# Optimization experiments

Hardware: AMD Instinct MI355X
Metric: run time of the kernel (lower is better)

## Reference

```python
"""One inference step of a Hymba-style hybrid streaming encoder (DEPTH layers).

Each layer has one pre-RMSNorm mixer sub-layer. A single combined input projection
produces, from the normalised residual, columns partitioned between two parallel
head groups:
  group A (8 heads x 64): chunked attention over the own chunk + previous 8 chunks
           (CHUNK=64, 576-key band) with a learned per-head bias indexed by clipped
           relative distance (streaming Conformer / U2 style);
  group B (8 heads x 64): forgetting attention (FoX): softmax logits plus
           sum_{s<j<=t} log sigmoid(w_f.x_j + b_f), per-frame causal, no other
           positional encoding, swept in 128-query blocks.
Each group also gets a SiLU gate path of its own width (Mamba-style widening) that
multiplies the group output; both gated outputs are concatenated and sent through
one output projection, added to the residual. A final RMSNorm follows the stack.

Inputs:
  x_prompt      (BATCH, SEQ, D_MODEL)            first frames of new streams (pos 0..SEQ-1)
  x_sample      (DEC_BATCH, DEC_SEQ, D_MODEL)    next frames of running streams (pos PAST_LEN..)
  cache_a_k/v   (DEPTH, DEC_BATCH, LA, H_A, HEAD_DIM)  LA = min(8*CHUNK, PAST_LEN) newest rows
  cache_b_k/v   (DEPTH, DEC_BATCH, PAST_LEN, H_B, HEAD_DIM)
  cache_b_logf  (DEPTH, DEC_BATCH, PAST_LEN, H_B)   per-row, per-head log forget value
  weights: norm_gain (DEPTH,D), w_in (DEPTH,D,D_IN), b_forget (DEPTH,H_B),
           rel_bias (DEPTH,H_A,2*MAX_REL+1), w_out (DEPTH,D_MIX,D), final_gain (D,)
Output tuple:
  (y_prompt (BATCH,SEQ,D), y_sample (DEC_BATCH,DEC_SEQ,D),
   new_a_k_prompt, new_a_v_prompt (DEPTH,BATCH,min(8*CHUNK,SEQ),H_A,HEAD_DIM),
   new_b_k_prompt, new_b_v_prompt (DEPTH,BATCH,SEQ,H_B,HEAD_DIM),
   new_b_logf_prompt (DEPTH,BATCH,SEQ,H_B),
   new_a_k_sample, new_a_v_sample (DEPTH,DEC_BATCH,DEC_SEQ,H_A,HEAD_DIM),
   new_b_k_sample, new_b_v_sample (DEPTH,DEC_BATCH,DEC_SEQ,H_B,HEAD_DIM),
   new_b_logf_sample (DEPTH,DEC_BATCH,DEC_SEQ,H_B))
"""
import jax, jax.numpy as jnp
from jax import lax
import numpy as np


D_MODEL = 1024
BATCH = 32
SEQ = 2048
DEPTH = 1
DEC_BATCH = 8
DEC_SEQ = 32
PAST_LEN = 2048

CHUNK = 64
N_LEFT_CHUNKS = 8
LEFT_WINDOW = N_LEFT_CHUNKS * CHUNK
BAND = LEFT_WINDOW + CHUNK
HEAD_DIM = 64
D_MIX = D_MODEL
D_A = D_MIX // 2
D_B = D_MIX - D_A
H_A = D_A // HEAD_DIM
H_B = D_B // HEAD_DIM
MAX_REL = 128
N_REL = 2 * MAX_REL + 1
Q_BLOCK = 128
RMS_EPS = 1e-6
MASK_VALUE = -1e30
IN_SIZES = [D_A, D_A, D_A, D_A, D_B, D_B, D_B, D_B, H_B]
D_IN = sum(IN_SIZES)
IN_SPLITS = [int(s) for s in np.cumsum(IN_SIZES)[:-1]]


def rmsnorm(x, g):
    xf = x.astype(jnp.float32)
    y = xf * lax.rsqrt(jnp.mean(xf * xf, axis=-1, keepdims=True) + RMS_EPS)
    return (y * g.astype(jnp.float32)).astype(x.dtype)


def project(h, w_in, b_f):
    """Single combined input projection, columns partitioned among the head groups."""
    B, S, _ = h.shape
    z = jnp.einsum('bsd,de->bse', h, w_in)
    qa, ka, va, ga, qb, kb, vb, gb, zf = jnp.split(z, IN_SPLITS, axis=-1)
    heads_a = lambda t: t.reshape(B, S, H_A, HEAD_DIM)
    heads_b = lambda t: t.reshape(B, S, H_B, HEAD_DIM)
    logf = jax.nn.log_sigmoid(zf.astype(jnp.float32) + b_f.astype(jnp.float32))
    return heads_a(qa), heads_a(ka), heads_a(va), ga, heads_b(qb), heads_b(kb), heads_b(vb), gb, logf


def rel_bias_lookup(rel_bias, rel):
    idx = jnp.clip(rel, -MAX_REL, MAX_REL) + MAX_REL
    return rel_bias[:, idx].astype(jnp.float32)


def band_attend(q, k, v, bias, valid):
    s = jnp.einsum('bqhd,bkhd->bhqk', q, k).astype(jnp.float32) * (HEAD_DIM ** -0.5) + bias[None]
    s = jnp.where(valid[None, None], s, MASK_VALUE)
    p = jax.nn.softmax(s, axis=-1)
    return jnp.einsum('bhqk,bkhd->bqhd', p.astype(v.dtype), v)


def forget_attend(q, k, v, cq, ck, valid):
    s = jnp.einsum('bqhd,bkhd->bhqk', q, k).astype(jnp.float32) * (HEAD_DIM ** -0.5)
    s = s + jnp.transpose(cq, (0, 2, 1))[..., :, None] - jnp.transpose(ck, (0, 2, 1))[..., None, :]
    s = jnp.where(valid[None, None], s, MASK_VALUE)
    p = jax.nn.softmax(s, axis=-1)
    return jnp.einsum('bhqk,bkhd->bqhd', p.astype(v.dtype), v)


def chunk_attn_prompt(q, k, v, rel_bias):
    """Group A, no history: each chunk attends to its gathered 9-chunk key band."""
    B, S, H, D = q.shape
    nc = S // CHUNK
    pad = ((0, 0), (LEFT_WINDOW, 0), (0, 0), (0, 0))
    kp = jnp.pad(k, pad)
    vp = jnp.pad(v, pad)
    qc = jnp.swapaxes(q.reshape(B, nc, CHUNK, H, D), 0, 1)
    i = jnp.arange(CHUNK)[:, None]
    j = jnp.arange(BAND)[None, :]
    bias = rel_bias_lookup(rel_bias, i + LEFT_WINDOW - j)

    def one_chunk(args):
        n, qn = args
        kn = lax.dynamic_slice_in_dim(kp, n * CHUNK, BAND, axis=1)
        vn = lax.dynamic_slice_in_dim(vp, n * CHUNK, BAND, axis=1)
        valid = (n * CHUNK - LEFT_WINDOW + j) >= 0
        return band_attend(qn, kn, vn, bias, valid)

    out = lax.map(one_chunk, (jnp.arange(nc), qc))
    return jnp.swapaxes(out, 0, 1).reshape(B, S, H, D)


def chunk_attn_sample(q, k, v, cache_k, cache_v, rel_bias):
    """Group A, new chunk starting at PAST_LEN: reads cached band rows + own chunk."""
    T = q.shape[1]
    L = cache_k.shape[1]
    kc = jnp.concatenate([cache_k.astype(k.dtype), k], axis=1)
    vc = jnp.concatenate([cache_v.astype(v.dtype), v], axis=1)
    rel = jnp.arange(T)[:, None] + L - jnp.arange(L + T)[None, :]
    bias = rel_bias_lookup(rel_bias, rel)
    valid = jnp.ones((T, L + T), dtype=bool)
    return band_attend(q, kc, vc, bias, valid)


def forget_attn_prompt(q, k, v, logf):
    """Group B, no history: per-frame causal FoX attention in 128-query blocks."""
    B, S, H, D = q.shape
    nb = S // Q_BLOCK
    c = jnp.cumsum(logf, axis=1)
    qb = jnp.swapaxes(q.reshape(B, nb, Q_BLOCK, H, D), 0, 1)
    cb = jnp.swapaxes(c.reshape(B, nb, Q_BLOCK, H), 0, 1)
    kpos = jnp.arange(S)

    def one_block(args):
        n, qn, cn = args
        qpos = n * Q_BLOCK + jnp.arange(Q_BLOCK)
        valid = kpos[None, :] <= qpos[:, None]
        return forget_attend(qn, k, v, cn, c, valid)

    out = lax.map(one_block, (jnp.arange(nb), qb, cb))
    return jnp.swapaxes(out, 0, 1).reshape(B, S, H, D)


def forget_attn_sample(q, k, v, logf, cache_k, cache_v, cache_logf):
    """Group B with the full cached past (positions 0..PAST_LEN-1)."""
    T = q.shape[1]
    P = cache_k.shape[1]
    kc = jnp.concatenate([cache_k.astype(k.dtype), k], axis=1)
    vc = jnp.concatenate([cache_v.astype(v.dtype), v], axis=1)
    c = jnp.cumsum(jnp.concatenate([cache_logf.astype(jnp.float32), logf], axis=1), axis=1)
    cq = c[:, P:]
    valid = jnp.arange(P + T)[None, :] <= (P + jnp.arange(T))[:, None]
    return forget_attend(q, kc, vc, cq, c, valid)


def merge_out(oa, ga, ob, gb, w_out):
    B, S = oa.shape[:2]
    ya = oa.reshape(B, S, D_A) * jax.nn.silu(ga)
    yb = ob.reshape(B, S, D_B) * jax.nn.silu(gb)
    return jnp.einsum('bse,ed->bsd', jnp.concatenate([ya, yb], axis=-1), w_out)


def setup_inputs(seed: int = 0) -> dict:
    key = jax.random.key(seed)
    ks = jax.random.split(key, 16)
    la = min(LEFT_WINDOW, PAST_LEN)
    f32 = jnp.float32
    return {
        "x_prompt": jax.random.normal(ks[0], (BATCH, SEQ, D_MODEL), f32),
        "x_sample": jax.random.normal(ks[1], (DEC_BATCH, DEC_SEQ, D_MODEL), f32),
        "cache_a_k": jax.random.normal(ks[2], (DEPTH, DEC_BATCH, la, H_A, HEAD_DIM), f32),
        "cache_a_v": jax.random.normal(ks[3], (DEPTH, DEC_BATCH, la, H_A, HEAD_DIM), f32),
        "cache_b_k": jax.random.normal(ks[4], (DEPTH, DEC_BATCH, PAST_LEN, H_B, HEAD_DIM), f32),
        "cache_b_v": jax.random.normal(ks[5], (DEPTH, DEC_BATCH, PAST_LEN, H_B, HEAD_DIM), f32),
        "cache_b_logf": jax.nn.log_sigmoid(1.0 + 0.5 * jax.random.normal(ks[6], (DEPTH, DEC_BATCH, PAST_LEN, H_B), f32)),
        "norm_gain": 1.0 + 0.01 * jax.random.normal(ks[7], (DEPTH, D_MODEL), f32),
        "w_in": jax.random.normal(ks[8], (DEPTH, D_MODEL, D_IN), f32) * D_MODEL ** -0.5,
        "b_forget": 1.0 + 0.1 * jax.random.normal(ks[9], (DEPTH, H_B), f32),
        "rel_bias": 0.1 * jax.random.normal(ks[10], (DEPTH, H_A, N_REL), f32),
        "w_out": jax.random.normal(ks[11], (DEPTH, D_MIX, D_MODEL), f32) * D_MIX ** -0.5,
        "final_gain": 1.0 + 0.01 * jax.random.normal(ks[12], (D_MODEL,), f32),
    }


def reference(x_prompt, x_sample, cache_a_k, cache_a_v, cache_b_k, cache_b_v, cache_b_logf,
              norm_gain, w_in, b_forget, rel_bias, w_out, final_gain):
    xp = x_prompt
    xs = x_sample
    a_k_p, a_v_p, b_k_p, b_v_p, b_f_p = [], [], [], [], []
    a_k_s, a_v_s, b_k_s, b_v_s, b_f_s = [], [], [], [], []
    keep_a = min(LEFT_WINDOW, xp.shape[1])
    for l in range(DEPTH):
        hp = rmsnorm(xp, norm_gain[l])
        qa, ka, va, ga, qb, kb, vb, gb, logf = project(hp, w_in[l], b_forget[l])
        oa = chunk_attn_prompt(qa, ka, va, rel_bias[l])
        ob = forget_attn_prompt(qb, kb, vb, logf)
        xp = xp + merge_out(oa, ga, ob, gb, w_out[l])
        a_k_p.append(ka[:, -keep_a:])
        a_v_p.append(va[:, -keep_a:])
        b_k_p.append(kb)
        b_v_p.append(vb)
        b_f_p.append(logf)

        hs = rmsnorm(xs, norm_gain[l])
        qa, ka, va, ga, qb, kb, vb, gb, logf = project(hs, w_in[l], b_forget[l])
        oa = chunk_attn_sample(qa, ka, va, cache_a_k[l], cache_a_v[l], rel_bias[l])
        ob = forget_attn_sample(qb, kb, vb, logf, cache_b_k[l], cache_b_v[l], cache_b_logf[l])
        xs = xs + merge_out(oa, ga, ob, gb, w_out[l])
        a_k_s.append(ka)
        a_v_s.append(va)
        b_k_s.append(kb)
        b_v_s.append(vb)
        b_f_s.append(logf)

    y_prompt = rmsnorm(xp, final_gain)
    y_sample = rmsnorm(xs, final_gain)
    return (y_prompt, y_sample,
            jnp.stack(a_k_p), jnp.stack(a_v_p), jnp.stack(b_k_p), jnp.stack(b_v_p), jnp.stack(b_f_p),
            jnp.stack(a_k_s), jnp.stack(a_v_s), jnp.stack(b_k_s), jnp.stack(b_v_s), jnp.stack(b_f_s))
```

## Files before the change

### kernel.hip

```cpp
#include <hip/hip_runtime.h>
#include <hip/hip_cooperative_groups.h>
#include <cstdio>
#include <cstdint>
namespace cg = cooperative_groups;
namespace pg8 {
#define PG8_LAS __attribute__((address_space(3)))
typedef unsigned short bf16_t;
typedef short bf16x8 __attribute__((ext_vector_type(8)));
typedef float f32x4 __attribute__((ext_vector_type(4)));
typedef unsigned u32x4 __attribute__((ext_vector_type(4)));
constexpr int BM = 256, BK = 64, HALF = 128, HTB = HALF * BK * 2  , STAGE_BYTES = 8 * HTB, NXCD = 8, WGM = 8;

__host__ __device__ __forceinline__ int lds_byte(int r, int c) { const int st = (r >> 4) * 2 + (c >> 5), rr = r & 15, cc = c & 31, ob = rr * 64 + cc * 2; return st * 1024 + (ob ^ (((ob >> 9) & 1) << 5)); }
__host__ __device__ __forceinline__ void stage_rc(int b, int& R, int& C) { const int st = b / 1024, sb = b % 1024, swz = sb ^ (((sb >> 9) & 1) << 5); R = (st >> 1) * 16 + swz / 64; C = (st & 1) * 32 + (swz % 64) / 2; }
__host__ __device__ __forceinline__ int perm32(int rho) { const int n = rho >> 4, i = rho & 15; return 8 * (i >> 2) + 4 * n + (i & 3); }

struct Unit { int pm, pn; };
struct Gemm { const bf16_t* A; const bf16_t* Bt; int M, N, K; };

struct StaticOrder {
    int nM, nN, nwg, G, c;
    __host__ __device__ void init(int M, int N, int G_, int c_) { nM = M / BM; nN = N / BM; nwg = nM * nN; G = G_; c = c_; }
    __host__ __device__ bool next(int i, Unit& u) const {
        const long L = (long)i * G + c; if (L >= nwg) return false;
// ... 169 lines not shown
    const float* gain; const float* win; const float* bfg; const float* relb; const float* wout; const float* fgain;
    float* out; unsigned char* ws;
};

__device__ __forceinline__ float wave_sum(float v) {
#pragma unroll
    for (int o = 1; o < 64; o <<= 1) v += __shfl_xor(v, o);
    return v;
}
typedef float f32x2_t __attribute__((ext_vector_type(2))); typedef __bf16 bf16x2_t __attribute__((ext_vector_type(2)));
__device__ __forceinline__ unsigned pk2(float lo, float hi) { f32x2_t v = {lo, hi}; bf16x2_t b = __builtin_convertvector(v, bf16x2_t); return __builtin_bit_cast(unsigned, b); }
__device__ __forceinline__ float bf_lo(unsigned w) { return __uint_as_float(w << 16); }
__device__ __forceinline__ float bf_hi(unsigned w) { return __uint_as_float(w & 0xffff0000u); }

struct EpiProj {
    static constexpr bool PERM = true, AFTER_DRAIN = false;
    unsigned char* ws; float* out;
    __device__ __forceinline__ void operator()(const pg8::f32x4 (&acc)[2][2][4][2], const pg8::Unit& u, int wr, int wc, int fr, int fq) const {
        const int seg = u.pn >> 1, kind = seg & 3, grp = seg >> 2;
        const bool smp = (u.pm == MP / 256);
        const bool kv = (kind == 1 || kind == 2);
        const int colw = (u.pn & 1) * 256 + wc * 32 + 8 * fq;
        bf16_t* bbase = (bf16_t*)(ws + WS_SEG + (size_t)seg * SEG_STRIDE);
        int sL = 0, sP = 0;
        if (smp && kv) {
            if (grp == 0) { bbase = (bf16_t*)(ws + (kind == 1 ? WS_KAS : WS_VAS)); sL = LAS_LEN; sP = LAC; }
            else          { bbase = (bf16_t*)(ws + (kind == 1 ? WS_KBS : WS_VBS)); sL = LBS_LEN; sP = PAST; }
        }
        float* fdst = nullptr; unsigned frow0 = 0;
        if (kv) {
            if (smp) { fdst = out + (grp == 0 ? (kind == 1 ? O_AKS : O_AVS) : (kind == 1 ? O_BKS : O_BVS)); }
            else if (grp == 1) { fdst = out + (kind == 1 ? O_BKP : O_BVP); frow0 = (unsigned)u.pm * 256u; }
            else if ((u.pm & 7) >= 6) { fdst = out + (kind == 1 ? O_AKP : O_AVP); frow0 = (unsigned)(u.pm >> 3) * 512u + (unsigned)((u.pm & 7) - 6) * 256u; }
        }
        const int hd0 = (u.pn & 1) * 4 + (wc >> 1), dcol = (wc & 1) * 32 + 8 * fq;
        const unsigned bat = (unsigned)(u.pm >> 3), t0 = (unsigned)(u.pm & 7) * 256u;
#pragma unroll
        for (int ai = 0; ai < 2; ++ai)
#pragma unroll
            for (int m = 0; m < 4; ++m) {
                const int rt = ai * 128 + wr * 64 + m * 16 + fr;
#pragma unroll
                for (int bj = 0; bj < 2; ++bj) {
                    const unsigned head = (unsigned)(hd0 + 2 * bj);
                    const unsigned bidx = sL ? ((((unsigned)(rt >> 5) * 8u + head) * (unsigned)sL + (unsigned)(sP + (rt & 31))) * 64u + (unsigned)dcol)
                                             : (((bat * 8u + head) * 2048u + t0 + (unsigned)rt) * 64u + (unsigned)dcol);
                    pg8::f32x4 v0 = acc[ai][bj][m][0], v1 = acc[ai][bj][m][1];
                    if (fdst) { float* fp = fdst + ((frow0 + (unsigned)rt) * 512u + (unsigned)(colw + bj * 128)); *(pg8::f32x4*)fp = v0; *(pg8::f32x4*)(fp + 4) = v1; }
                    if (kind == 0) { v0 = v0 * QSCALE; v1 = v1 * QSCALE; }
                    else if (kind == 3) {
#pragma unroll
                        for (int e = 0; e < 4; ++e) {
                            v0[e] = v0[e] * __builtin_amdgcn_rcpf(1.0f + __builtin_amdgcn_exp2f(-LOG2E * v0[e]));
                            v1[e] = v1[e] * __builtin_amdgcn_rcpf(1.0f + __builtin_amdgcn_exp2f(-LOG2E * v1[e]));
                        }
                    }
                    pg8::u32x4 w; w.x = pk2(v0[0], v0[1]); w.y = pk2(v0[2], v0[3]); w.z = pk2(v1[0], v1[1]); w.w = pk2(v1[2], v1[3]);
                    *(pg8::u32x4*)(bbase + bidx) = w;
                }
            }
    }
};

struct EpiOut {
    static constexpr bool PERM = true, AFTER_DRAIN = false;
    bf16_t* mo;
    __device__ __forceinline__ void operator()(const pg8::f32x4 (&acc)[2][2][4][2], const pg8::Unit& u, int wr, int wc, int fr, int fq) const {
        const unsigned c0 = (unsigned)(u.pn * 256 + wc * 32 + 8 * fq);
#pragma unroll
        for (int ai = 0; ai < 2; ++ai)
#pragma unroll
            for (int m = 0; m < 4; ++m) {
                const unsigned grow = (unsigned)u.pm * 256u + (unsigned)(ai * 128 + wr * 64 + m * 16 + fr);
#pragma unroll
                for (int bj = 0; bj < 2; ++bj) {
                    const pg8::f32x4 v0 = acc[ai][bj][m][0], v1 = acc[ai][bj][m][1];
                    pg8::u32x4 w; w.x = pk2(v0[0], v0[1]); w.y = pk2(v0[2], v0[3]); w.z = pk2(v1[0], v1[1]); w.w = pk2(v1[2], v1[3]);
                    *(pg8::u32x4*)(mo + (grow * 1024u + c0 + (unsigned)(bj * 128))) = w;
                }
            }
    }
};

__device__ __forceinline__ void p0_transpose_item(const float* W, int ldw, int ncols, int K, bf16_t* WT, LAS float* scr, int item, int lane) {
    const int nblk = ncols / 32, kb = item / nblk, nb = item % nblk, k0 = 64 * kb, n0 = 32 * nb;
#pragma unroll 8
    for (int i = 0; i < 32; ++i) { const int kk = 2 * i + (lane >> 5); scr[kk * 33 + (lane & 31)] = W[(size_t)(k0 + kk) * ldw + n0 + (lane & 31)]; }
    asm volatile("s_waitcnt lgkmcnt(0)" ::: "memory");
    const int c = lane & 7;
#pragma unroll
    for (int j = 0; j < 4; ++j) { const int n = (lane >> 3) + 8 * j; const LAS float* s = scr + (8 * c) * 33 + n;
        u32x4 o; o.x = pk2(s[0 * 33], s[1 * 33]); o.y = pk2(s[2 * 33], s[3 * 33]); o.z = pk2(s[4 * 33], s[5 * 33]); o.w = pk2(s[6 * 33], s[7 * 33]);
        *(u32x4*)(WT + (size_t)(n0 + n) * K + k0 + 8 * c) = o; }
    asm volatile("s_waitcnt lgkmcnt(0)" ::: "memory");
}

__device__ __forceinline__ void conv_chunk(const float* src, bf16_t* dst, int c, int pshift, int L) {
    const int row = c >> 6, col8 = c & 63, b = row >> pshift, pos = row & ((1 << pshift) - 1);
    const f32x4 a = *(const f32x4*)(src + (size_t)c * 8), d = *(const f32x4*)(src + (size_t)c * 8 + 4);
    u32x4 o; o.x = pk2(a[0], a[1]); o.y = pk2(a[2], a[3]); o.z = pk2(d[0], d[1]); o.w = pk2(d[2], d[3]);
    *(u32x4*)(dst + (((size_t)(b * 8 + (col8 >> 3)) * L + pos) * 64 + (col8 & 7) * 8)) = o;
}

__device__ __forceinline__ void phase0(const Params& P, LAS unsigned char* lds, int tid, int lane, int wave) {
    const int G = gridDim.x, gw = blockIdx.x * 8 + wave, NGW = G * 8;
    bf16_t* Win_t = (bf16_t*)(P.ws + WS_WIN); bf16_t* Wout_t = (bf16_t*)(P.ws + WS_WOUT); bf16_t* H = (bf16_t*)(P.ws + WS_H);
    LAS float* wfL = (LAS float*)(lds + 69632);
    for (int i = tid; i < 1024 * 8; i += 512) wfL[i] = P.win[(size_t)(i >> 3) * DIN + 4096 + (i & 7)];
    LAS float* scr = (LAS float*)(lds + wave * 8704);
    for (int it = gw; it < 2048 + 512; it += NGW) {
        if (it < 2048) p0_transpose_item(P.win, DIN, 4096, 1024, Win_t, scr, it, lane);
        else p0_transpose_item(P.wout, 1024, 1024, 1024, Wout_t, scr, it - 2048, lane);
    }
    __syncthreads();
    f32x4 g4[4];
#pragma unroll
    for (int j = 0; j < 4; ++j) g4[j] = *(const f32x4*)(P.gain + 4 * lane + 256 * j);
    const float bfv = P.bfg[lane & 7];
    for (int m = gw; m < MT; m += NGW) {
        const float* xrow = (m < MP) ? P.xp + (size_t)m * 1024 : P.xs + (size_t)(m - MP) * 1024;
        f32x4 v[4]; float ss = 0.f;
#pragma unroll
        for (int j = 0; j < 4; ++j) { v[j] = *(const f32x4*)(xrow + 4 * lane + 256 * j); ss += (v[j][0] * v[j][0] + v[j][1] * v[j][1]) + (v[j][2] * v[j][2] + v[j][3] * v[j][3]); }
        ss = wave_sum(ss);
        const float rstd = 1.0f / sqrtf(ss * (1.0f / 1024.0f) + RMS_EPS);
        float z0 = 0.f, z1 = 0.f, z2 = 0.f, z3 = 0.f, z4 = 0.f, z5 = 0.f, z6 = 0.f, z7 = 0.f;
#pragma unroll
        for (int j = 0; j < 4; ++j) {
            const f32x4 hv = v[j] * rstd * g4[j];
            u32x2 w; w.x = pk2(hv[0], hv[1]); w.y = pk2(hv[2], hv[3]);
            *(u32x2*)(H + (size_t)m * 1024 + 4 * lane + 256 * j) = w;
#pragma unroll
            for (int e = 0; e < 4; ++e) {
                const int k = 4 * lane + 256 * j + e;
                const f32x4 w0 = *(const LAS f32x4*)(wfL + k * 8), w1 = *(const LAS f32x4*)(wfL + k * 8 + 4);
                z0 += hv[e] * w0[0]; z1 += hv[e] * w0[1]; z2 += hv[e] * w0[2]; z3 += hv[e] * w0[3];
                z4 += hv[e] * w1[0]; z5 += hv[e] * w1[1]; z6 += hv[e] * w1[2]; z7 += hv[e] * w1[3];
            }
        }
        z0 = wave_sum(z0); z1 = wave_sum(z1); z2 = wave_sum(z2); z3 = wave_sum(z3); z4 = wave_sum(z4); z5 = wave_sum(z5); z6 = wave_sum(z6); z7 = wave_sum(z7);
        float zs = z0; zs = (lane == 1) ? z1 : zs; zs = (lane == 2) ? z2 : zs; zs = (lane == 3) ? z3 : zs; zs = (lane == 4) ? z4 : zs; zs = (lane == 5) ? z5 : zs; zs = (lane == 6) ? z6 : zs; zs = (lane == 7) ? z7 : zs;
        if (lane < 8) {
            const float t = zs + bfv;
            const float lf = fminf(t, 0.f) - log1pf(expf(-fabsf(t)));
            if (m < MP) P.out[O_LFP + (size_t)m * 8 + lane] = lf; else P.out[O_LFS + (size_t)(m - MP) * 8 + lane] = lf;
        }
    }
    const int gt = blockIdx.x * 512 + tid, NT = G * 512;
    for (int c = gt; c < NSB * LAC * 64; c += NT) { conv_chunk(P.cak, (bf16_t*)(P.ws + WS_KAS), c, 9, LAS_LEN); conv_chunk(P.cav, (bf16_t*)(P.ws + WS_VAS), c, 9, LAS_LEN); }
    for (int c = gt; c < NSB * PAST * 64; c += NT) { conv_chunk(P.cbk, (bf16_t*)(P.ws + WS_KBS), c, 11, LBS_LEN); conv_chunk(P.cbv, (bf16_t*)(P.ws + WS_VBS), c, 11, LBS_LEN); }
}

template <int PER, class LD>
__device__ __forceinline__ void block_cumsum(int n, LD load, float* dst, LAS float* red, int tid) {
    const int lane = tid & 63, w = tid >> 6;
    float v[PER]; float run = 0.f;
#pragma unroll
    for (int e = 0; e < PER; ++e) { const int t = tid * PER + e; const float x = (t < n) ? load(t) : 0.f; run += x; v[e] = run; }
    float inc = run;
#pragma unroll
    for (int o = 1; o < 64; o <<= 1) { const float y = __shfl_up(inc, o); if (lane >= o) inc += y; }
    if (lane == 63) red[w] = inc;
    __syncthreads();
    float off = inc - run;
#pragma unroll
    for (int i = 0; i < 8; ++i) off += (i < w) ? red[i] : 0.f;
// ... 90 lines not shown
                                       const LAS unsigned char* buf, unsigned vaddr, int r32, int hi) {
    bf16x8 ka[4], kc[4];
#pragma unroll
    for (int d0 = 0; d0 < 4; ++d0) { const int o = r32 * 128 + (((d0 * 2 + hi) ^ ((r32 >> 1) & 7)) << 4); ka[d0] = *(const LAS bf16x8*)(buf + o); kc[d0] = *(const LAS bf16x8*)(buf + 4096 + o); }
    f32x16 sa, sb;
    if (MODE == 1) {
        const float nm = cq - S.m;
#pragma unroll
        for (int g = 0; g < 4; ++g) { const f32x4 c0 = *(const LAS f32x4*)(tab + t * 64 + 8 * g + 4 * hi), c1 = *(const LAS f32x4*)(tab + t * 64 + 32 + 8 * g + 4 * hi);
#pragma unroll
            for (int e = 0; e < 4; ++e) { sa[4 * g + e] = nm - c0[e]; sb[4 * g + e] = nm - c1[e]; } }
    } else {
        if (qpos0 - (t * 64 + 31) >= 128) {
            const float c = cfar - S.m;
#pragma unroll
            for (int r = 0; r < 16; ++r) sa[r] = c;
        } else {
            const int dd = qpos0 + r32 - t * 64 + 128;
#pragma unroll
            for (int r = 0; r < 16; ++r) { int idx = dd - crow(r, hi); idx = idx < 0 ? 0 : (idx > 256 ? 256 : idx); sa[r] = tab[idx] - S.m; }
        }
        if (qpos0 - (t * 64 + 63) >= 128) {
            const float c = cfar - S.m;
#pragma unroll
            for (int r = 0; r < 16; ++r) sb[r] = c;
        } else {
            const int dd = qpos0 + r32 - t * 64 - 32 + 128;
#pragma unroll
            for (int r = 0; r < 16; ++r) { int idx = dd - crow(r, hi); idx = idx < 0 ? 0 : (idx > 256 ? 256 : idx); sb[r] = tab[idx] - S.m; }
        }
    }
#pragma unroll
    for (int d0 = 0; d0 < 4; ++d0) { sa = __builtin_amdgcn_mfma_f32_32x32x16_bf16(ka[d0], qf[d0], sa, 0, 0, 0); sb = __builtin_amdgcn_mfma_f32_32x32x16_bf16(kc[d0], qf[d0], sb, 0, 0, 0); }
    s16x4 vlo[8], vhi[8];
#define ATT_TR(dst, off) asm volatile("ds_read_b64_tr_b16 %0, %1 offset:%c2" : "=&v"(dst) : "v"(vaddr), "i"(off) : "memory")
    ATT_TR(vlo[0], 0);           ATT_TR(vhi[0], 1024);          ATT_TR(vlo[1], 2048);        ATT_TR(vhi[1], 3072);
    ATT_TR(vlo[2], 512);         ATT_TR(vhi[2], 1536);          ATT_TR(vlo[3], 2560);        ATT_TR(vhi[3], 3584);
    ATT_TR(vlo[4], 4096 + 0);    ATT_TR(vhi[4], 4096 + 1024);   ATT_TR(vlo[5], 4096 + 2048); ATT_TR(vhi[5], 4096 + 3072);
    ATT_TR(vlo[6], 4096 + 512);  ATT_TR(vhi[6], 4096 + 1536);   ATT_TR(vlo[7], 4096 + 2560); ATT_TR(vhi[7], 4096 + 3584);
#undef ATT_TR
    if (MODE == 1 && diag) {
        const int qrel = qpos0 - t * 64 + r32;
#pragma unroll
        for (int r = 0; r < 16; ++r) { if (crow(r, hi) > qrel) sa[r] = -1e30f; if (crow(r, hi) + 32 > qrel) sb[r] = -1e30f; }
    }
    float r0 = max3f(sa[0], sa[1], sa[2]), r1 = max3f(sb[0], sb[1], sb[2]);
#pragma unroll
    for (int r = 3; r < 15; r += 2) { r0 = max3f(r0, sa[r], sa[r + 1]); r1 = max3f(r1, sb[r], sb[r + 1]); }
    float rm = max3f(r0, r1, fmaxf(sa[15], sb[15]));
    rm = xhalf_max(rm);
    if (first || __any(rm > THR)) {
        const float dl = first ? rm : fmaxf(rm, 0.f); S.m += dl;
        const float f = first ? 1.0f : __builtin_amdgcn_exp2f(-dl); S.l *= f;
#pragma unroll
        for (int r = 0; r < 16; ++r) { sa[r] -= dl; sb[r] -= dl; S.o0[r] *= f; S.o1[r] *= f; }
    }
    float l0 = 0.f, l1 = 0.f, l2 = 0.f, l3 = 0.f;
#pragma unroll
    for (int r = 0; r < 16; r += 2) { sa[r] = __builtin_amdgcn_exp2f(sa[r]); sa[r + 1] = __builtin_amdgcn_exp2f(sa[r + 1]); sb[r] = __builtin_amdgcn_exp2f(sb[r]); sb[r + 1] = __builtin_amdgcn_exp2f(sb[r + 1]);
        l0 += sa[r]; l1 += sa[r + 1]; l2 += sb[r]; l3 += sb[r + 1]; }
    S.l += (l0 + l1) + (l2 + l3);
    u32x4 pa0, pa1, pb0, pb1;
    pa0.x = pk2(sa[0], sa[1]); pa0.y = pk2(sa[2], sa[3]); pa0.z = pk2(sa[4], sa[5]); pa0.w = pk2(sa[6], sa[7]);
    pa1.x = pk2(sa[8], sa[9]); pa1.y = pk2(sa[10], sa[11]); pa1.z = pk2(sa[12], sa[13]); pa1.w = pk2(sa[14], sa[15]);
    pb0.x = pk2(sb[0], sb[1]); pb0.y = pk2(sb[2], sb[3]); pb0.z = pk2(sb[4], sb[5]); pb0.w = pk2(sb[6], sb[7]);
    pb1.x = pk2(sb[8], sb[9]); pb1.y = pk2(sb[10], sb[11]); pb1.z = pk2(sb[12], sb[13]); pb1.w = pk2(sb[14], sb[15]);
    asm volatile("s_waitcnt lgkmcnt(0)" ::: "memory");
    __builtin_amdgcn_sched_barrier(0);
#define ATT_VF(i) (bf16x8){vlo[i][0], vlo[i][1], vlo[i][2], vlo[i][3], vhi[i][0], vhi[i][1], vhi[i][2], vhi[i][3]}
#define ATT_PF(x) __builtin_bit_cast(bf16x8, x)
    S.o0 = __builtin_amdgcn_mfma_f32_32x32x16_bf16(ATT_VF(0), ATT_PF(pa0), S.o0, 0, 0, 0);
    S.o1 = __builtin_amdgcn_mfma_f32_32x32x16_bf16(ATT_VF(2), ATT_PF(pa0), S.o1, 0, 0, 0);
    S.o0 = __builtin_amdgcn_mfma_f32_32x32x16_bf16(ATT_VF(1), ATT_PF(pa1), S.o0, 0, 0, 0);
    S.o1 = __builtin_amdgcn_mfma_f32_32x32x16_bf16(ATT_VF(3), ATT_PF(pa1), S.o1, 0, 0, 0);
    S.o0 = __builtin_amdgcn_mfma_f32_32x32x16_bf16(ATT_VF(4), ATT_PF(pb0), S.o0, 0, 0, 0);
    S.o1 = __builtin_amdgcn_mfma_f32_32x32x16_bf16(ATT_VF(6), ATT_PF(pb0), S.o1, 0, 0, 0);
    S.o0 = __builtin_amdgcn_mfma_f32_32x32x16_bf16(ATT_VF(5), ATT_PF(pb1), S.o0, 0, 0, 0);
    S.o1 = __builtin_amdgcn_mfma_f32_32x32x16_bf16(ATT_VF(7), ATT_PF(pb1), S.o1, 0, 0, 0);
#undef ATT_VF
#undef ATT_PF
}
__device__ __forceinline__ unsigned v_lane_off(int lane) { return (unsigned)((4 * (lane >> 5) + ((lane & 15) >> 2)) * 64 + ((lane >> 4) & 1) * 32 + (lane & 3) * 8); }

__device__ __forceinline__ void finish(St& S, bf16_t* Yrow, const bf16_t* __restrict__ Grow, int r32, int hi) {
    const float inv = 1.0f / xhalf_sum(S.l);
#pragma unroll
    for (int db = 0; db < 2; ++db)
#pragma unroll
        for (int g = 0; g < 4; ++g) {
            const int d = 32 * db + 8 * g + 4 * hi;
            const u32x2 gw2 = *(const u32x2*)(Grow + r32 * 64 + d);
            const float a0 = (db ? S.o1[4 * g + 0] : S.o0[4 * g + 0]) * inv * bf_lo(gw2.x), a1 = (db ? S.o1[4 * g + 1] : S.o0[4 * g + 1]) * inv * bf_hi(gw2.x);
            const float a2 = (db ? S.o1[4 * g + 2] : S.o0[4 * g + 2]) * inv * bf_lo(gw2.y), a3 = (db ? S.o1[4 * g + 3] : S.o0[4 * g + 3]) * inv * bf_hi(gw2.y);
            u32x2 w; w.x = pk2(a0, a1); w.y = pk2(a2, a3);
            *(u32x2*)(Yrow + (size_t)r32 * 1024 + d) = w;
        }
}

template <int MODE>
__device__ __forceinline__ void super_unit(const bf16_t* __restrict__ Qrow, const bf16_t* __restrict__ Kb, const bf16_t* __restrict__ Vb, int T0, int T1, int t_lo, int t_hi, int qpos0,
                                           const LAS float* tab, bf16_t* Yrow, const bf16_t* __restrict__ Grow, LAS unsigned char* ring, int tid, int lane) {
    asm volatile("" : "+v"(tid)); lane = tid & 63;
    const int r32 = lane & 31, hi = lane >> 5;
    bf16x8 qf[4];
#pragma unroll
    for (int d0 = 0; d0 < 4; ++d0) qf[d0] = *(const bf16x8*)(Qrow + r32 * 64 + d0 * 16 + hi * 8);
    const int key = tid >> 3, ch = tid & 7, sub = key >> 5, k32 = key & 31;
    const int koff = sub * 4096 + k32 * 128 + ((ch ^ ((k32 >> 1) & 7)) << 4);
    const int voff = 8192 + sub * 4096 + (k32 >> 3) * 1024 + (ch >> 2) * 512 + (k32 & 7) * 64 + (ch & 3) * 16;
    const bf16_t* kg = Kb + tid * 8;
    const bf16_t* vg = Vb + tid * 8;
    u32x4 ka = *(const u32x4*)(kg + (size_t)T0 * 4096), va = *(const u32x4*)(vg + (size_t)T0 * 4096), kb2 = ka, vb2 = va;
    if (T0 + 1 < T1) { kb2 = *(const u32x4*)(kg + (size_t)(T0 + 1) * 4096); vb2 = *(const u32x4*)(vg + (size_t)(T0 + 1) * 4096); }
    *(LAS u32x4*)(ring + (T0 & 1) * 16384 + koff) = ka; *(LAS u32x4*)(ring + (T0 & 1) * 16384 + voff) = va;
    const float cq = (MODE == 1) ? tab[qpos0 + r32] : 0.f;
    const float cfar = (MODE == 0) ? tab[256] : 0.f;
    const unsigned vl = v_lane_off(lane);
    St S; st_init(S);
    asm volatile("" :: "v"(qf[0]), "v"(qf[1]), "v"(qf[2]), "v"(qf[3]));
    __syncthreads();
    for (int t = T0; t < T1; t += 2) {
        {
            if (t + 2 < T1) { ka = *(const u32x4*)(kg + (size_t)(t + 2) * 4096); va = *(const u32x4*)(vg + (size_t)(t + 2) * 4096); }
            LAS unsigned char* buf = ring + (t & 1) * 16384;
            if (t >= t_lo && t < t_hi)
                step64<MODE>(S, qf, t, qpos0, t == t_hi - 1, t == t_lo, cq, cfar, tab, buf, (unsigned)(unsigned long)(buf + 8192) + vl, r32, hi);
            if (t + 1 < T1) { LAS unsigned char* nb = ring + ((t + 1) & 1) * 16384; *(LAS u32x4*)(nb + koff) = kb2; *(LAS u32x4*)(nb + voff) = vb2; }
            __syncthreads();
        }
        if (t + 1 < T1) {
            const int t1 = t + 1;
            if (t1 + 2 < T1) { kb2 = *(const u32x4*)(kg + (size_t)(t1 + 2) * 4096); vb2 = *(const u32x4*)(vg + (size_t)(t1 + 2) * 4096); }
            LAS unsigned char* buf = ring + (t1 & 1) * 16384;
            if (t1 >= t_lo && t1 < t_hi)
                step64<MODE>(S, qf, t1, qpos0, t1 == t_hi - 1, t1 == t_lo, cq, cfar, tab, buf, (unsigned)(unsigned long)(buf + 8192) + vl, r32, hi);
            if (t1 + 1 < T1) { LAS unsigned char* nb = ring + ((t1 + 1) & 1) * 16384; *(LAS u32x4*)(nb + koff) = ka; *(LAS u32x4*)(nb + voff) = va; }
            __syncthreads();
        }
    }
    finish(S, Yrow, Grow, r32, hi);
}

template <int MODE>
__device__ __forceinline__ void split_unit(const bf16_t* __restrict__ Qrow, const bf16_t* __restrict__ Kb, const bf16_t* __restrict__ Vb, int kb0, int kb1, int kdiag, int qpos0,
                                           const LAS float* tab, bf16_t* Yrow, const bf16_t* __restrict__ Grow, LAS unsigned char* stage0, int wave, int lane) {
    asm volatile("" : "+v"(lane));
    const int r32 = lane & 31, hi = lane >> 5;
    LAS unsigned char* st = stage0 + wave * 8704;
    bf16x8 qf[4];
#pragma unroll
    for (int d0 = 0; d0 < 4; ++d0) qf[d0] = *(const bf16x8*)(Qrow + r32 * 64 + d0 * 16 + hi * 8);
    const int skey = lane >> 3, sch = lane & 7;
    const int kwA = skey * 128 + ((sch ^ (skey >> 1)) << 4), kwB = skey * 128 + ((sch ^ ((skey >> 1) + 4)) << 4);
    const int vw0 = 4096 + (sch >> 2) * 512 + skey * 64 + (sch & 3) * 16;
    const bf16_t* kg = Kb + lane * 8;
    const bf16_t* vg = Vb + lane * 8;
    const unsigned vaddr = (unsigned)(unsigned long)(st + 4096) + v_lane_off(lane);
    u32x4 kr[4], vr[4];
#pragma unroll
    for (int i = 0; i < 4; ++i) { kr[i] = *(const u32x4*)(kg + (size_t)(kb0 * 32 + 8 * i) * 64); vr[i] = *(const u32x4*)(vg + (size_t)(kb0 * 32 + 8 * i) * 64); }
    const float cq = (MODE == 1) ? tab[qpos0 + r32] : 0.f;
    const float cfar = (MODE == 0) ? tab[256] : 0.f;
    St S; st_init(S);
    asm volatile("" :: "v"(qf[0]), "v"(qf[1]), "v"(qf[2]), "v"(qf[3]));
    for (int kb = kb0; kb < kb1; ++kb) {
#pragma unroll
        for (int i = 0; i < 4; ++i) { *(LAS u32x4*)(st + ((i & 1) ? kwB : kwA) + i * 1024) = kr[i]; *(LAS u32x4*)(st + vw0 + i * 1024) = vr[i]; }
        if (kb + 1 < kb1) {
#pragma unroll
            for (int i = 0; i < 4; ++i) { kr[i] = *(const u32x4*)(kg + (size_t)((kb + 1) * 32 + 8 * i) * 64); vr[i] = *(const u32x4*)(vg + (size_t)((kb + 1) * 32 + 8 * i) * 64); }
        }
        step<MODE>(S, qf, kb, qpos0, kb == kdiag, kb == kb0, cq, cfar, tab, st, vaddr, r32, hi);
    }
    LAS float* part = (LAS float*)st;
    const float lt = xhalf_sum(S.l);
    part[0 * 64 + lane] = S.m; part[1 * 64 + lane] = lt;
#pragma unroll
    for (int r = 0; r < 16; ++r) { part[(2 + r) * 64 + lane] = S.o0[r]; part[(18 + r) * 64 + lane] = S.o1[r]; }
    __syncthreads();
    {
        const int db = wave & 1, g = wave >> 1;
        float mw[8]; float M = -3.0e38f;
#pragma unroll
        for (int w = 0; w < 8; ++w) { mw[w] = ((const LAS float*)(stage0 + w * 8704))[lane]; M = fmaxf(M, mw[w]); }
        float L = 0.f, a0 = 0.f, a1 = 0.f, a2 = 0.f, a3 = 0.f;
#pragma unroll
        for (int w = 0; w < 8; ++w) {
            const LAS float* pw = (const LAS float*)(stage0 + w * 8704);
            const float sc = __builtin_amdgcn_exp2f(mw[w] - M);
            L += sc * pw[64 + lane];
            const int base = (2 + 16 * db + 4 * g) * 64 + lane;
            a0 += sc * pw[base]; a1 += sc * pw[base + 64]; a2 += sc * pw[base + 128]; a3 += sc * pw[base + 192];
        }
        const float inv = 1.0f / L;
        const int d = 32 * db + 8 * g + 4 * hi;
        const u32x2 gw2 = *(const u32x2*)(Grow + r32 * 64 + d);
        u32x2 wv; wv.x = pk2(a0 * inv * bf_lo(gw2.x), a1 * inv * bf_hi(gw2.x)); wv.y = pk2(a2 * inv * bf_lo(gw2.y), a3 * inv * bf_hi(gw2.y));
        *(u32x2*)(Yrow + (size_t)r32 * 1024 + d) = wv;
    }
    __syncthreads();
}
}

__device__ __forceinline__ void phase2(const Params& P, LAS unsigned char* lds, int tid, int lane, int wave) {
    LAS float* c2p = (LAS float*)(lds);
    LAS float* c2s = (LAS float*)(lds + 8192);
    LAS float* rb2 = (LAS float*)(lds + 8192 + 8448);
    LAS unsigned char* work = lds + 18432;
    for (int vb = blockIdx.x; vb < 256; vb += gridDim.x) {
        const int b = vb >> 3, h = vb & 7;
        __syncthreads();
        {
            const float* C2P = (const float*)(P.ws + WS_C2P); const float* C2S = (const float*)(P.ws + WS_C2S);
            for (int i = tid; i < 2048; i += 512) c2p[i] = C2P[(size_t)vb * 2048 + i];
            if (vb < 64) for (int i = tid; i < LBS_LEN; i += 512) c2s[i] = C2S[(size_t)vb * LBS_LEN + i];
            for (int i = tid; i < NREL; i += 512) rb2[i] = P.relb[h * NREL + i] * LOG2E;
        }
        __syncthreads();
        if (vb < 128) {
            const int mode = vb < 64, bs = (vb & 63) >> 3;
            const size_t qrow = (size_t)MP + bs * NST;
            const int L = mode ? LBS_LEN : LAS_LEN, nb = L / 32;
            const size_t kvo = (size_t)(bs * 8 + h) * L * 64;
// ... 6 lines not shown
            else      att::split_unit<0>(Qrow, (const bf16_t*)(P.ws + WS_KAS) + kvo, (const bf16_t*)(P.ws + WS_VAS) + kvo, kb0, kb1, -1, LAC, rb2, Yrow, Grow, work, wave, lane);
        }
        for (int it = 0; it < 16; ++it) {
            const int mode = it < 8, u = it & 7;
            const int hc = 8 * u + wave;
            const size_t qrow = (size_t)b * SEQ + hc * 32;
            const size_t ho = (size_t)(b * 8 + h) * 2048 * 64;
            const bf16_t* Qrow = (const bf16_t*)(P.ws + WS_SEG + (size_t)(mode ? 4 : 0) * SEG_STRIDE) + ho + (size_t)hc * 32 * 64;
            const bf16_t* Grow = (const bf16_t*)(P.ws + WS_SEG + (size_t)(mode ? 7 : 3) * SEG_STRIDE) + ho + (size_t)hc * 32 * 64;
            const bf16_t* Kb = (const bf16_t*)(P.ws + WS_SEG + (size_t)(mode ? 5 : 1) * SEG_STRIDE) + ho;
            const bf16_t* Vb = (const bf16_t*)(P.ws + WS_SEG + (size_t)(mode ? 6 : 2) * SEG_STRIDE) + ho;
            bf16_t* Yrow = (bf16_t*)(P.ws + WS_H) + qrow * 1024 + (mode ? 512 : 0) + h * 64;
            if (mode) {
                att::super_unit<1>(Qrow, Kb, Vb, 0, 4 * u + 4, 0, (hc >> 1) + 1, hc * 32, c2p, Yrow, Grow, work, tid, lane);
            } else {
                const int n = hc >> 1, lo = (n - 8) < 0 ? 0 : (n - 8), t0 = (4 * u - 8) < 0 ? 0 : (4 * u - 8);
                att::super_unit<0>(Qrow, Kb, Vb, t0, 4 * u + 4, lo, n + 1, hc * 32, rb2, Yrow, Grow, work, tid, lane);
            }
        }
    }
}

__device__ __forceinline__ void phase4(const Params& P, int lane, int wave) {
    const int gw = blockIdx.x * 8 + wave, NGW = gridDim.x * 8;
    const bf16_t* mo = (const bf16_t*)(P.ws + WS_SEG);
    f32x4 g4[4];
#pragma unroll
    for (int j = 0; j < 4; ++j) g4[j] = *(const f32x4*)(P.fgain + 4 * lane + 256 * j);
    f32x4 v[4]; u32x2 mv[4];
    int m = gw;
    if (m < MT) {
        const float* xrow = (m < MP) ? P.xp + (size_t)m * 1024 : P.xs + (size_t)(m - MP) * 1024;
#pragma unroll
        for (int j = 0; j < 4; ++j) { v[j] = *(const f32x4*)(xrow + 4 * lane + 256 * j); mv[j] = *(const u32x2*)(mo + (size_t)m * 1024 + 4 * lane + 256 * j); }
    }
    for (; m < MT; m += NGW) {
        f32x4 r[4]; float ss = 0.f;
#pragma unroll
        for (int j = 0; j < 4; ++j) {
            r[j][0] = v[j][0] + bf_lo(mv[j].x); r[j][1] = v[j][1] + bf_hi(mv[j].x); r[j][2] = v[j][2] + bf_lo(mv[j].y); r[j][3] = v[j][3] + bf_hi(mv[j].y);
            ss += (r[j][0] * r[j][0] + r[j][1] * r[j][1]) + (r[j][2] * r[j][2] + r[j][3] * r[j][3]);
        }
        const int mn = m + NGW;
        if (mn < MT) {
            const float* xrow = (mn < MP) ? P.xp + (size_t)mn * 1024 : P.xs + (size_t)(mn - MP) * 1024;
#pragma unroll
            for (int j = 0; j < 4; ++j) { v[j] = *(const f32x4*)(xrow + 4 * lane + 256 * j); mv[j] = *(const u32x2*)(mo + (size_t)mn * 1024 + 4 * lane + 256 * j); }
        }
        ss = wave_sum(ss);
        const float rstd = 1.0f / sqrtf(ss * (1.0f / 1024.0f) + RMS_EPS);
        float* row = P.out + (size_t)m * 1024;
#pragma unroll
        for (int j = 0; j < 4; ++j) *(f32x4*)(row + 4 * lane + 256 * j) = r[j] * rstd * g4[j];
    }
}

#define LOAD_PARAMS() const Params& P = Parg
__device__ __forceinline__ int my_tid() { int t = (int)threadIdx.x; asm volatile("" : "+v"(t)); return t; }
#define MY_TID() my_tid()
__global__ void __launch_bounds__(512, 2) hymba_fwd(Params Parg) {
    extern __shared__ __attribute__((aligned(16))) unsigned char lds_raw[];
    LAS unsigned char* lds = (LAS unsigned char*)lds_raw;
    cg::grid_group grid = cg::this_grid();
    const int wave = __builtin_amdgcn_readfirstlane((int)threadIdx.x >> 6);

    {   LOAD_PARAMS(); const int tid = MY_TID();
        phase0(P, lds, tid, tid & 63, wave); }
    grid.sync();

    {
        LOAD_PARAMS(); const int tid = MY_TID();
        LAS float* red = (LAS float*)(lds);
        for (int u = blockIdx.x; u < 256; u += gridDim.x) {
            const int b = u >> 3, h = u & 7;
            const float* src = P.out + O_LFP + ((size_t)b * SEQ) * 8 + h;
            block_cumsum<4>(SEQ, [&](int t) { return src[(size_t)t * 8]; }, (float*)(P.ws + WS_C2P) + (size_t)u * 2048, red, tid);
        }
        for (int u = blockIdx.x; u < 64; u += gridDim.x) {
            const int b = u >> 3, h = u & 7;
            const float* src0 = P.cblf + ((size_t)b * PAST) * 8 + h;
            const float* src1 = P.out + O_LFS + ((size_t)b * NST) * 8 + h;
            block_cumsum<5>(LBS_LEN, [&](int t) { return t < PAST ? src0[(size_t)t * 8] : src1[(size_t)(t - PAST) * 8]; }, (float*)(P.ws + WS_C2S) + (size_t)u * LBS_LEN, red, tid);
        }
        pg8::Gemm g{(const bf16_t*)(P.ws + WS_H), (const bf16_t*)(P.ws + WS_WIN), MT, 4096, 1024};
        pg8::StaticOrder S; S.init(MT, 4096, (int)gridDim.x, (int)blockIdx.x);
        EpiProj E{P.ws, P.out};
        pg8::gemm_phase<EpiProj, pg8::StaticOrder, true, true>(lds, g, S, E, tid);
    }
    grid.sync();

    {   LOAD_PARAMS(); const int tid = MY_TID();
        phase2(P, lds, tid, tid & 63, wave); }
    grid.sync();

    {
        LOAD_PARAMS(); const int tid = MY_TID();
        pg8::Gemm g{(const bf16_t*)(P.ws + WS_H), (const bf16_t*)(P.ws + WS_WOUT), MT, 1024, 1024};
        pg8::StaticOrder S; S.init(MT, 1024, (int)gridDim.x, (int)blockIdx.x);
        EpiOut E{(bf16_t*)(P.ws + WS_SEG)};
        pg8::gemm_phase<EpiOut, pg8::StaticOrder, true, true>(lds, g, S, E, tid);
    }
    grid.sync();

    {   LOAD_PARAMS(); const int tid = MY_TID();
        phase4(P, (int)__builtin_amdgcn_mbcnt_hi(~0u, __builtin_amdgcn_mbcnt_lo(~0u, 0u)), wave); }
}

extern "C" void kernel_launch(void* const* d_in, const int* in_sizes, int n_in, void* d_out, int out_size, void* d_ws, size_t ws_size, hipStream_t stream) {
    static int grid = 0;
    if (grid == 0) {
        if (n_in != 13 || in_sizes[0] != MP * 1024 || (size_t)out_size != O_END || ws_size < WS_END) {
            fprintf(stderr, "kernel_launch: shape mismatch: n_in %d in0 %d out %d (want %zu) ws %zu (want %zu)\n", n_in, n_in > 0 ? in_sizes[0] : -1, out_size, (size_t)O_END, ws_size, (size_t)WS_END);
            grid = -1; return;
        }
        int dev = 0, cus = 0, per_cu = 0;
        hipGetDevice(&dev);
        hipDeviceGetAttribute(&cus, hipDeviceAttributeMultiprocessorCount, dev);
        hipFuncSetAttribute((const void*)hymba_fwd, hipFuncAttributeMaxDynamicSharedMemorySize, LDS_BYTES);
        hipOccupancyMaxActiveBlocksPerMultiprocessor(&per_cu, (const void*)hymba_fwd, 512, LDS_BYTES);
        if (per_cu < 1 || cus < 1) { fprintf(stderr, "kernel_launch: occupancy query gave %d blocks/CU on %d CUs\n", per_cu, cus); grid = -1; return; }
        grid = cus * per_cu;
        if (grid > 256) grid = 256;
    }
    if (grid < 0) return;
    Params p{};
    p.xp = (const float*)d_in[0]; p.xs = (const float*)d_in[1]; p.cak = (const float*)d_in[2]; p.cav = (const float*)d_in[3]; p.cbk = (const float*)d_in[4]; p.cbv = (const float*)d_in[5];
    p.cblf = (const float*)d_in[6]; p.gain = (const float*)d_in[7]; p.win = (const float*)d_in[8]; p.bfg = (const float*)d_in[9]; p.relb = (const float*)d_in[10]; p.wout = (const float*)d_in[11];
    p.fgain = (const float*)d_in[12]; p.out = (float*)d_out; p.ws = (unsigned char*)d_ws;
    void* args[] = {&p};
    hipError_t e = hipLaunchCooperativeKernel((const void*)hymba_fwd, dim3(grid), dim3(512), args, LDS_BYTES, stream);
    if (e != hipSuccess) fprintf(stderr, "cooperative launch failed: %s (grid %d)\n", hipGetErrorString(e), grid);
}
```

Before: 1.527 ms.

## Use async global-to-LDS triple buffering in attention and mini-GEMMs for sample rows

The attention super_unit now loads K/V tiles with global_load_lds into a three-slot LDS ring, using one barrier per tile instead of register-staged double buffering. The finish epilogue goes through LDS so gate reads and output writes become wide coalesced 16-byte accesses. The sample-stream rows, which are not a multiple of 256, are split out of the big tiled GEMMs into small 64x64 MFMA mini-GEMMs read straight from global memory, so the large GEMMs no longer pad a partial tile. The mini-GEMMs reproduce the epilogue logic inline, which risks layout mistakes, and the larger ring and staging area raise LDS use.

```diff
diff --git a/kernel.hip b/kernel.hip
--- a/kernel.hip
+++ b/kernel.hip
@@ -275,6 +275,23 @@
     }
 };
 
+template <class F>
+__device__ __forceinline__ void mini_gemm64(const bf16_t* __restrict__ A, const bf16_t* __restrict__ Bt, int wave, int lane, F&& epi) {
+    const int fr = lane & 15, fq = lane >> 4;
+    const bf16_t* ap = A + (size_t)(16 * (wave >> 1) + fr) * 1024 + 8 * fq;
+    const bf16_t* b0 = Bt + (size_t)(32 * (wave & 1) + fr) * 1024 + 8 * fq;
+    const bf16_t* b1 = b0 + 16 * 1024;
+    f32x4 acc0 = {0.f, 0.f, 0.f, 0.f}, acc1 = {0.f, 0.f, 0.f, 0.f};
+#pragma unroll 8
+    for (int ks = 0; ks < 32; ++ks) {
+        const bf16x8 a = *(const bf16x8*)(ap + ks * 32), x0 = *(const bf16x8*)(b0 + ks * 32), x1 = *(const bf16x8*)(b1 + ks * 32);
+        acc0 = __builtin_amdgcn_mfma_f32_16x16x32_bf16(x0, a, acc0, 0, 0, 0);
+        acc1 = __builtin_amdgcn_mfma_f32_16x16x32_bf16(x1, a, acc1, 0, 0, 0);
+    }
+    const int row = 16 * (wave >> 1) + fr, col = 32 * (wave & 1) + 4 * fq;
+    epi(row, col, acc0); epi(row, col + 16, acc1);
+}
+
 __device__ __forceinline__ void p0_transpose_item(const float* W, int ldw, int ncols, int K, bf16_t* WT, LAS float* scr, int item, int lane) {
     const int nblk = ncols / 32, kb = item / nblk, nb = item % nblk, k0 = 64 * kb, n0 = 32 * nb;
 #pragma unroll 8
@@ -531,63 +548,71 @@
 }
 __device__ __forceinline__ unsigned v_lane_off(int lane) { return (unsigned)((4 * (lane >> 5) + ((lane & 15) >> 2)) * 64 + ((lane >> 4) & 1) * 32 + (lane & 3) * 8); }
 
-__device__ __forceinline__ void finish(St& S, bf16_t* Yrow, const bf16_t* __restrict__ Grow, int r32, int hi) {
+__device__ __forceinline__ void finish(St& S, bf16_t* Yrow, const bf16_t* __restrict__ Grow, LAS unsigned char* ostage, int lane) {
+    const int r32 = lane & 31, hi = lane >> 5;
     const float inv = 1.0f / xhalf_sum(S.l);
 #pragma unroll
     for (int db = 0; db < 2; ++db)
 #pragma unroll
         for (int g = 0; g < 4; ++g) {
-            const int d = 32 * db + 8 * g + 4 * hi;
-            const u32x2 gw2 = *(const u32x2*)(Grow + r32 * 64 + d);
-            const float a0 = (db ? S.o1[4 * g + 0] : S.o0[4 * g + 0]) * inv * bf_lo(gw2.x), a1 = (db ? S.o1[4 * g + 1] : S.o0[4 * g + 1]) * inv * bf_hi(gw2.x);
-            const float a2 = (db ? S.o1[4 * g + 2] : S.o0[4 * g + 2]) * inv * bf_lo(gw2.y), a3 = (db ? S.o1[4 * g + 3] : S.o0[4 * g + 3]) * inv * bf_hi(gw2.y);
-            u32x2 w; w.x = pk2(a0, a1); w.y = pk2(a2, a3);
-            *(u32x2*)(Yrow + (size_t)r32 * 1024 + d) = w;
-        }
-}
+            f32x4 v;
+#pragma unroll
+            for (int e2 = 0; e2 < 4; ++e2) v[e2] = (db ? S.o1[4 * g + e2] : S.o0[4 * g + e2]) * inv;
+            *(LAS f32x4*)(ostage + r32 * 272 + (32 * db + 8 * g + 4 * hi) * 4) = v;
+        }
+    asm volatile("s_waitcnt lgkmcnt(0)" ::: "memory");
+#pragma unroll
+    for (int i = 0; i < 4; ++i) {
+        const int row = i * 8 + (lane >> 3), c8 = lane & 7;
+        const f32x4 a = *(const LAS f32x4*)(ostage + row * 272 + c8 * 32), b = *(const LAS f32x4*)(ostage + row * 272 + c8 * 32 + 16);
+        const u32x4 gw = *(const u32x4*)(Grow + row * 64 + c8 * 8);
+        u32x4 w;
+        w.x = pk2(a[0] * bf_lo(gw.x), a[1] * bf_hi(gw.x)); w.y = pk2(a[2] * bf_lo(gw.y), a[3] * bf_hi(gw.y));
+        w.z = pk2(b[0] * bf_lo(gw.z), b[1] * bf_hi(gw.z)); w.w = pk2(b[2] * bf_lo(gw.w), b[3] * bf_hi(gw.w));
+        *(u32x4*)(Yrow + (size_t)row * 1024 + c8 * 8) = w;
+    }
+    asm volatile("s_waitcnt lgkmcnt(0)" ::: "memory");
+}
+
+__device__ __forceinline__ void glds16(const void* gsrc, unsigned lds_dst) { unsigned keep;
+    asm volatile("s_mov_b32 %0, m0\n\ts_mov_b32 m0, %2\n\ts_nop 0\n\tglobal_load_lds_dwordx4 %1, off\n\ts_mov_b32 m0, %0" : "=&s"(keep) : "v"(gsrc), "s"(lds_dst) : "memory"); }
 
 template <int MODE>
 __device__ __forceinline__ void super_unit(const bf16_t* __restrict__ Qrow, const bf16_t* __restrict__ Kb, const bf16_t* __restrict__ Vb, int T0, int T1, int t_lo, int t_hi, int qpos0,
                                            const LAS float* tab, bf16_t* Yrow, const bf16_t* __restrict__ Grow, LAS unsigned char* ring, int tid, int lane) {
     asm volatile("" : "+v"(tid)); lane = tid & 63;
     const int r32 = lane & 31, hi = lane >> 5;
+    const int w = __builtin_amdgcn_readfirstlane(tid >> 6);
     bf16x8 qf[4];
 #pragma unroll
     for (int d0 = 0; d0 < 4; ++d0) qf[d0] = *(const bf16x8*)(Qrow + r32 * 64 + d0 * 16 + hi * 8);
-    const int key = tid >> 3, ch = tid & 7, sub = key >> 5, k32 = key & 31;
-    const int koff = sub * 4096 + k32 * 128 + ((ch ^ ((k32 >> 1) & 7)) << 4);
-    const int voff = 8192 + sub * 4096 + (k32 >> 3) * 1024 + (ch >> 2) * 512 + (k32 & 7) * 64 + (ch & 3) * 16;
-    const bf16_t* kg = Kb + tid * 8;
-    const bf16_t* vg = Vb + tid * 8;
-    u32x4 ka = *(const u32x4*)(kg + (size_t)T0 * 4096), va = *(const u32x4*)(vg + (size_t)T0 * 4096), kb2 = ka, vb2 = va;
-    if (T0 + 1 < T1) { kb2 = *(const u32x4*)(kg + (size_t)(T0 + 1) * 4096); vb2 = *(const u32x4*)(vg + (size_t)(T0 + 1) * 4096); }
-    *(LAS u32x4*)(ring + (T0 & 1) * 16384 + koff) = ka; *(LAS u32x4*)(ring + (T0 & 1) * 16384 + voff) = va;
+    const int kkey = 8 * w + (lane >> 3), kch = (lane & 7) ^ ((kkey >> 1) & 7);
+    const int vkey = 8 * w + ((lane >> 2) & 7), vch = 4 * ((lane >> 5) & 1) + (lane & 3);
+    const bf16_t* kg = Kb + kkey * 64 + kch * 8;
+    const bf16_t* vg = Vb + vkey * 64 + vch * 8;
+    const unsigned ring0 = (unsigned)(unsigned long)ring;
+    const unsigned kdst = (unsigned)__builtin_amdgcn_readfirstlane(ring0 + w * 1024), vdst = kdst + 8192;
     const float cq = (MODE == 1) ? tab[qpos0 + r32] : 0.f;
     const float cfar = (MODE == 0) ? tab[256] : 0.f;
     const unsigned vl = v_lane_off(lane);
     St S; st_init(S);
     asm volatile("" :: "v"(qf[0]), "v"(qf[1]), "v"(qf[2]), "v"(qf[3]));
-    __syncthreads();
-    for (int t = T0; t < T1; t += 2) {
-        {
-            if (t + 2 < T1) { ka = *(const u32x4*)(kg + (size_t)(t + 2) * 4096); va = *(const u32x4*)(vg + (size_t)(t + 2) * 4096); }
-            LAS unsigned char* buf = ring + (t & 1) * 16384;
-            if (t >= t_lo && t < t_hi)
-                step64<MODE>(S, qf, t, qpos0, t == t_hi - 1, t == t_lo, cq, cfar, tab, buf, (unsigned)(unsigned long)(buf + 8192) + vl, r32, hi);
-            if (t + 1 < T1) { LAS unsigned char* nb = ring + ((t + 1) & 1) * 16384; *(LAS u32x4*)(nb + koff) = kb2; *(LAS u32x4*)(nb + voff) = vb2; }
-            __syncthreads();
-        }
-        if (t + 1 < T1) {
-            const int t1 = t + 1;
-            if (t1 + 2 < T1) { kb2 = *(const u32x4*)(kg + (size_t)(t1 + 2) * 4096); vb2 = *(const u32x4*)(vg + (size_t)(t1 + 2) * 4096); }
-            LAS unsigned char* buf = ring + (t1 & 1) * 16384;
-            if (t1 >= t_lo && t1 < t_hi)
-                step64<MODE>(S, qf, t1, qpos0, t1 == t_hi - 1, t1 == t_lo, cq, cfar, tab, buf, (unsigned)(unsigned long)(buf + 8192) + vl, r32, hi);
-            if (t1 + 1 < T1) { LAS unsigned char* nb = ring + ((t1 + 1) & 1) * 16384; *(LAS u32x4*)(nb + koff) = ka; *(LAS u32x4*)(nb + voff) = va; }
-            __syncthreads();
-        }
-    }
-    finish(S, Yrow, Grow, r32, hi);
+    int s0 = 0, s1 = 16384, s2 = 32768;
+    glds16(kg + (size_t)T0 * 4096, kdst + s0); glds16(vg + (size_t)T0 * 4096, vdst + s0);
+    if (T0 + 1 < T1) { glds16(kg + (size_t)(T0 + 1) * 4096, kdst + s1); glds16(vg + (size_t)(T0 + 1) * 4096, vdst + s1);
+                       asm volatile("s_waitcnt vmcnt(2) lgkmcnt(0)\n\ts_barrier" ::: "memory"); }
+    else             { asm volatile("s_waitcnt vmcnt(0) lgkmcnt(0)\n\ts_barrier" ::: "memory"); }
+    for (int t = T0; t < T1; ++t) {
+        const bool more = (t + 2 < T1);
+        if (more) { glds16(kg + (size_t)(t + 2) * 4096, kdst + s2); glds16(vg + (size_t)(t + 2) * 4096, vdst + s2); }
+        LAS unsigned char* buf = ring + s0;
+        if (t >= t_lo && t < t_hi)
+            step64<MODE>(S, qf, t, qpos0, t == t_hi - 1, t == t_lo, cq, cfar, tab, buf, (unsigned)(unsigned long)(buf + 8192) + vl, r32, hi);
+        if (more) asm volatile("s_waitcnt vmcnt(2) lgkmcnt(0)\n\ts_barrier" ::: "memory");
+        else      asm volatile("s_waitcnt vmcnt(0) lgkmcnt(0)\n\ts_barrier" ::: "memory");
+        const int sn = s0; s0 = s1; s1 = s2; s2 = sn;
+    }
+    finish(S, Yrow, Grow, ring + 49152 + w * 8704, lane);
 }
 
 template <int MODE>
@@ -760,8 +785,29 @@
             const float* src1 = P.out + O_LFS + ((size_t)b * NST) * 8 + h;
             block_cumsum<5>(LBS_LEN, [&](int t) { return t < PAST ? src0[(size_t)t * 8] : src1[(size_t)(t - PAST) * 8]; }, (float*)(P.ws + WS_C2S) + (size_t)u * LBS_LEN, red, tid);
         }
-        pg8::Gemm g{(const bf16_t*)(P.ws + WS_H), (const bf16_t*)(P.ws + WS_WIN), MT, 4096, 1024};
-        pg8::StaticOrder S; S.init(MT, 4096, (int)gridDim.x, (int)blockIdx.x);
+        for (int c = blockIdx.x; c < 256; c += gridDim.x) {
+            const int rg = c & 3, cg = c >> 2, seg = cg >> 3, head = cg & 7, kind = seg & 3, grp = seg >> 2;
+            const bool kv = (kind == 1 || kind == 2);
+            bf16_t* bdst; int L, Pn;
+            if (kv) { bdst = (bf16_t*)(P.ws + (grp == 0 ? (kind == 1 ? WS_KAS : WS_VAS) : (kind == 1 ? WS_KBS : WS_VBS))); L = grp == 0 ? LAS_LEN : LBS_LEN; Pn = grp == 0 ? LAC : PAST; }
+            else    { bdst = (bf16_t*)(P.ws + WS_SEG + (size_t)seg * SEG_STRIDE); L = 0; Pn = 0; }
+            float* fdst = kv ? P.out + (grp == 0 ? (kind == 1 ? O_AKS : O_AVS) : (kind == 1 ? O_BKS : O_BVS)) : nullptr;
+            mini_gemm64((const bf16_t*)(P.ws + WS_H) + (size_t)(MP + rg * 64) * 1024, (const bf16_t*)(P.ws + WS_WIN) + (size_t)cg * 64 * 1024, wave, tid & 63,
+                [&](int row, int col, f32x4 v) {
+                    const int r = rg * 64 + row;
+                    if (fdst) *(f32x4*)(fdst + (size_t)r * 512 + head * 64 + col) = v;
+                    if (kind == 0) v = v * QSCALE;
+                    else if (kind == 3) {
+#pragma unroll
+                        for (int e = 0; e < 4; ++e) v[e] = v[e] * __builtin_amdgcn_rcpf(1.0f + __builtin_amdgcn_exp2f(-LOG2E * v[e]));
+                    }
+                    const size_t bidx = kv ? (((size_t)((r >> 5) * 8 + head) * L + Pn + (r & 31)) * 64 + col) : (((size_t)(32 * 8 + head) * 2048 + r) * 64 + col);
+                    u32x2 w; w.x = pk2(v[0], v[1]); w.y = pk2(v[2], v[3]);
+                    *(u32x2*)(bdst + bidx) = w;
+                });
+        }
+        pg8::Gemm g{(const bf16_t*)(P.ws + WS_H), (const bf16_t*)(P.ws + WS_WIN), MP, 4096, 1024};
+        pg8::StaticOrder S; S.init(MP, 4096, (int)gridDim.x, (int)blockIdx.x);
         EpiProj E{P.ws, P.out};
         pg8::gemm_phase<EpiProj, pg8::StaticOrder, true, true>(lds, g, S, E, tid);
     }
@@ -773,8 +819,17 @@
 
     {
         LOAD_PARAMS(); const int tid = MY_TID();
-        pg8::Gemm g{(const bf16_t*)(P.ws + WS_H), (const bf16_t*)(P.ws + WS_WOUT), MT, 1024, 1024};
-        pg8::StaticOrder S; S.init(MT, 1024, (int)gridDim.x, (int)blockIdx.x);
+        for (int c = blockIdx.x; c < 64; c += gridDim.x) {
+            const int rg = c & 3, cg = c >> 2;
+            bf16_t* mo = (bf16_t*)(P.ws + WS_SEG);
+            mini_gemm64((const bf16_t*)(P.ws + WS_H) + (size_t)(MP + rg * 64) * 1024, (const bf16_t*)(P.ws + WS_WOUT) + (size_t)cg * 64 * 1024, wave, tid & 63,
+                [&](int row, int col, f32x4 v) {
+                    u32x2 w; w.x = pk2(v[0], v[1]); w.y = pk2(v[2], v[3]);
+                    *(u32x2*)(mo + (size_t)(MP + rg * 64 + row) * 1024 + cg * 64 + col) = w;
+                });
+        }
+        pg8::Gemm g{(const bf16_t*)(P.ws + WS_H), (const bf16_t*)(P.ws + WS_WOUT), MP, 1024, 1024};
+        pg8::StaticOrder S; S.init(MP, 1024, (int)gridDim.x, (int)blockIdx.x);
         EpiOut E{(bf16_t*)(P.ws + WS_SEG)};
         pg8::gemm_phase<EpiOut, pg8::StaticOrder, true, true>(lds, g, S, E, tid);
     }
```

Result: faster. 1.447 ms (-5.2%).
